# Kernel tuning notes

Hardware: AMD Instinct MI355X
Metric: run time of the kernel (lower is better)

The kernel has to match this reference:

```python
"""Hybrid Griffin-style decoder trunk: DEPTH layers, each = (adaLN-modulated pre-RMSNorm ->
parallel RG-LRU branch + stick-breaking attention branch, merged by per-channel sigmoid gates,
one output projection) followed by (adaLN-modulated pre-RMSNorm -> gated MLP with causal
depthwise conv between up-projection and activation).

Inputs:  x (BATCH, SEQ, D_MODEL) float32, c (BATCH, D_MODEL) float32, per-layer parameters
         stacked along a leading DEPTH axis.
Output:  (BATCH, SEQ, D_MODEL)
"""
import math
import jax, jax.numpy as jnp
from jax import lax
import numpy as np

D_MODEL = 1024
BATCH = 4
SEQ = 8192
DEPTH = 2

D_RNN = D_MODEL
RNN_HEADS = 8
RNN_BLOCK = D_RNN // RNN_HEADS
RNN_CONV = 4
RG_C = 8.0
ATT_HEADS = 8
HEAD_DIM = 128
ATT_WIDTH = ATT_HEADS * HEAD_DIM
Q_BLOCK = 128
D_FF = 3 * D_MODEL
FFN_CONV = 3
EPS = 1e-6
IN_SPLITS = (D_RNN, D_RNN, ATT_WIDTH, ATT_WIDTH, ATT_WIDTH, D_MODEL, D_MODEL)
D_IN = sum(IN_SPLITS)


def rmsnorm(x, g):
    x32 = x.astype(jnp.float32)
    y = x32 * lax.rsqrt(jnp.mean(x32 * x32, axis=-1, keepdims=True) + EPS)
    return (y * g.astype(jnp.float32)).astype(x.dtype)


def causal_dwconv(x, w, b):
    k_w = w.shape[0]
    s = x.shape[1]
    xp = jnp.pad(x, ((0, 0), (k_w - 1, 0), (0, 0)))
    out = b + w[0] * xp[:, 0:s]
    for k in range(1, k_w):
        out = out + w[k] * xp[:, k:k + s]
    return out


def rg_lru(x, wa, ba, wx, bx, lam):
    b_, s_, c_ = x.shape
    xh = x.reshape(b_, s_, RNN_HEADS, RNN_BLOCK)
    r = jax.nn.sigmoid(jnp.einsum('bshi,hij->bshj', xh, wa).reshape(b_, s_, c_) + ba)
    i = jax.nn.sigmoid(jnp.einsum('bshi,hij->bshj', xh, wx).reshape(b_, s_, c_) + bx)
    log_a = -RG_C * r.astype(jnp.float32) * jax.nn.softplus(-lam.astype(jnp.float32))
    a = jnp.exp(log_a)
    mult = jnp.sqrt(-jnp.expm1(2.0 * log_a))
    u = mult * (i * x).astype(jnp.float32)

    def step(h, inp):
        a_t, u_t = inp
        h = a_t * h + u_t
        return h, h

    h0 = jnp.zeros((b_, c_), jnp.float32)
    _, hs = lax.scan(step, h0, (jnp.swapaxes(a, 0, 1), jnp.swapaxes(u, 0, 1)))
    return jnp.swapaxes(hs, 0, 1).astype(x.dtype)


def head_rmsnorm(x, g):
    return rmsnorm(x, g)


def stick_breaking_attention(q, k, v):
    b_, s_, h_, d_ = q.shape
    nb = s_ // Q_BLOCK
    scale = 1.0 / math.sqrt(d_)
    kh = jnp.transpose(k, (0, 2, 1, 3))
    vh = jnp.transpose(v, (0, 2, 1, 3))
    qb = jnp.transpose(q.reshape(b_, nb, Q_BLOCK, h_, d_), (1, 0, 3, 2, 4))
    key_pos = jnp.arange(s_)

    def one_block(args):
        q_blk, blk = args
        q_pos = blk * Q_BLOCK + jnp.arange(Q_BLOCK)
        mask = key_pos[None, :] < q_pos[:, None]
        z = jnp.einsum('bhqd,bhkd->bhqk', q_blk, kh).astype(jnp.float32) * scale
        log_beta = jax.nn.log_sigmoid(z)
        log_1mb = jnp.where(mask, log_beta - z, 0.0)
        suffix = lax.cumsum(log_1mb, axis=3, reverse=True) - log_1mb
        attn = jnp.where(mask, jnp.exp(log_beta + suffix), 0.0)
        return jnp.einsum('bhqk,bhkd->bhqd', attn.astype(v.dtype), vh)

    out = lax.map(one_block, (qb, jnp.arange(nb)))
    return jnp.transpose(out, (1, 0, 3, 2, 4)).reshape(b_, s_, h_ * d_)


def setup_inputs(seed: int = 0) -> dict:
    key = jax.random.key(seed)
    ks = jax.random.split(key, 24)
    n = jax.random.normal
    L, D = DEPTH, D_MODEL
    u = jax.random.uniform(ks[10], (L, D_RNN), minval=0.9, maxval=0.999)
    a0 = u ** (1.0 / RG_C)
    lam = jnp.log(a0) - jnp.log1p(-a0)
    return {
        "x": n(ks[0], (BATCH, SEQ, D), jnp.float32),
        "c": n(ks[1], (BATCH, D), jnp.float32),
        "ada_w": n(ks[2], (L, D, 6 * D), jnp.float32) * (0.5 * D ** -0.5),
        "ada_b": n(ks[3], (L, 6 * D), jnp.float32) * 0.01,
        "norm1_g": 1.0 + 0.05 * n(ks[4], (L, D), jnp.float32),
        "w_in": n(ks[5], (L, D, D_IN), jnp.float32) * D ** -0.5,
        "conv_w": n(ks[6], (L, RNN_CONV, D_RNN), jnp.float32) * RNN_CONV ** -0.5,
        "conv_b": n(ks[7], (L, D_RNN), jnp.float32) * 0.01,
        "rg_wa": n(ks[8], (L, RNN_HEADS, RNN_BLOCK, RNN_BLOCK), jnp.float32) * RNN_BLOCK ** -0.5,
        "rg_ba": n(ks[9], (L, D_RNN), jnp.float32) * 0.01,
        "rg_wx": n(ks[11], (L, RNN_HEADS, RNN_BLOCK, RNN_BLOCK), jnp.float32) * RNN_BLOCK ** -0.5,
        "rg_bx": n(ks[12], (L, D_RNN), jnp.float32) * 0.01,
        "rg_lambda": lam.astype(jnp.float32),
        "q_norm_g": 1.0 + 0.05 * n(ks[13], (L, HEAD_DIM), jnp.float32),
        "k_norm_g": 1.0 + 0.05 * n(ks[14], (L, HEAD_DIM), jnp.float32),
        "w_out": n(ks[15], (L, D, D), jnp.float32) * D ** -0.5,
        "norm2_g": 1.0 + 0.05 * n(ks[16], (L, D), jnp.float32),
        "ffn_up": n(ks[17], (L, D, 2 * D_FF), jnp.float32) * D ** -0.5,
        "ffn_conv_w": n(ks[18], (L, FFN_CONV, 2 * D_FF), jnp.float32) * FFN_CONV ** -0.5,
        "ffn_conv_b": n(ks[19], (L, 2 * D_FF), jnp.float32) * 0.01,
        "ffn_down": n(ks[20], (L, D_FF, D), jnp.float32) * D_FF ** -0.5,
    }


def reference(x, c, ada_w, ada_b, norm1_g, w_in, conv_w, conv_b, rg_wa, rg_ba, rg_wx, rg_bx,
              rg_lambda, q_norm_g, k_norm_g, w_out, norm2_g, ffn_up, ffn_conv_w, ffn_conv_b,
              ffn_down):
    b_, s_, d_ = x.shape
    cuts = np.cumsum(IN_SPLITS)[:-1].tolist()
    for l in range(DEPTH):
        mod = c @ ada_w[l] + ada_b[l]
        sh1, sc1, gt1, sh2, sc2, gt2 = [m[:, None, :] for m in jnp.split(mod, 6, axis=-1)]

        h = rmsnorm(x, norm1_g[l]) * (1.0 + sc1) + sh1
        p = h @ w_in[l]
        xr, yr, q, k, v, ga, gb = jnp.split(p, cuts, axis=-1)

        xr = causal_dwconv(xr, conv_w[l], conv_b[l])
        y_a = rg_lru(xr, rg_wa[l], rg_ba[l], rg_wx[l], rg_bx[l], rg_lambda[l]) * jax.nn.gelu(yr)

        q = head_rmsnorm(q.reshape(b_, s_, ATT_HEADS, HEAD_DIM), q_norm_g[l])
        k = head_rmsnorm(k.reshape(b_, s_, ATT_HEADS, HEAD_DIM), k_norm_g[l])
        v = v.reshape(b_, s_, ATT_HEADS, HEAD_DIM)
        y_b = stick_breaking_attention(q, k, v)

        mix = jax.nn.sigmoid(ga) * y_a + jax.nn.sigmoid(gb) * y_b
        x = x + gt1 * (mix @ w_out[l])

        h2 = rmsnorm(x, norm2_g[l]) * (1.0 + sc2) + sh2
        up = causal_dwconv(h2 @ ffn_up[l], ffn_conv_w[l], ffn_conv_b[l])
        g_ff, v_ff = jnp.split(up, 2, axis=-1)
        x = x + gt2 * ((jax.nn.gelu(g_ff) * v_ff) @ ffn_down[l])
    return x
```

## Files before the change

### kernel.hip

```cpp
#include <hip/hip_runtime.h>
#include <hip/hip_cooperative_groups.h>
#include <cstdio>
#include <cstdint>
namespace cg = cooperative_groups;
__device__ __forceinline__ int opaque_tid(int wv) { int t; asm volatile("v_mbcnt_lo_u32_b32 %0, -1, 0\n\tv_mbcnt_hi_u32_b32 %0, -1, %0" : "=v"(t)); return t | (wv << 6); }
__device__ __forceinline__ int opaque_bid() { int t = blockIdx.x; asm volatile("" : "+s"(t)); return t; }
namespace pg8 {
#define PG8_LAS __attribute__((address_space(3)))
typedef unsigned short bf16_t;
typedef short bf16x8 __attribute__((ext_vector_type(8)));
typedef float f32x4 __attribute__((ext_vector_type(4)));
typedef unsigned u32x4 __attribute__((ext_vector_type(4)));
constexpr int BM = 256, BK = 64, HALF = 128, HTB = HALF * BK * 2  , STAGE_BYTES = 8 * HTB, NXCD = 8, WGM = 8;

__host__ __device__ __forceinline__ int lds_byte(int r, int c) { const int st = (r >> 4) * 2 + (c >> 5), rr = r & 15, cc = c & 31, ob = rr * 64 + cc * 2; return st * 1024 + (ob ^ (((ob >> 9) & 1) << 5)); }
__host__ __device__ __forceinline__ void stage_rc(int b, int& R, int& C) { const int st = b / 1024, sb = b % 1024, swz = sb ^ (((sb >> 9) & 1) << 5); R = (st >> 1) * 16 + swz / 64; C = (st & 1) * 32 + (swz % 64) / 2; }
__host__ __device__ __forceinline__ int perm32(int rho) { const int n = rho >> 4, i = rho & 15; return 8 * (i >> 2) + 4 * n + (i & 3); }

struct Unit { int pm, pn; };
struct Gemm { const bf16_t* A; const bf16_t* Bt; int M, N, K; };

struct StaticOrder {
    int nM, nN, nwg, G, c;
    __host__ __device__ void init(int M, int N, int G_, int c_) { nM = M / BM; nN = N / BM; nwg = nM * nN; G = G_; c = c_; }
// ... 208 lines not shown
            for (int n = 0; n < 2; ++n) gv[bj][n] = *(const f32x4*)(gate + (size_t)b * 6144 + col0 + bj * 128 + n * 16);
#pragma unroll
        for (int ai = 0; ai < 2; ++ai)
#pragma unroll
            for (int m = 0; m < 4; ++m) { const size_t off = (size_t)(row0 + ai * 128 + m * 16) * DM + col0;
#pragma unroll
                for (int bj = 0; bj < 2; ++bj)
#pragma unroll
                    for (int n = 0; n < 2; ++n) { const f32x4 r = *(const f32x4*)(res + off + bj * 128 + n * 16); *(f32x4*)(out + off + bj * 128 + n * 16) = r + gv[bj][n] * acc[ai][bj][m][n]; }
                asm volatile("" ::: "memory"); }
    }
};


#define XB_TMO      128
#define XB_XCNT(j)  (256  + 64 * (j))
#define XB_XSUB(j)  (1280 + 64 * (j))
#define XB_XGEN(j)  (2304 + 64 * (j))
#define XB_TOP      3328
#define XB_TOPGEN   3392
#define XCD_BAR_WORDS 3456
#define XB_SPIN_CAP (1u << 22)
__device__ __forceinline__ unsigned xb_ld(unsigned* p)              { return __hip_atomic_load(p, __ATOMIC_RELAXED, __HIP_MEMORY_SCOPE_AGENT); }
__device__ __forceinline__ unsigned xb_add(unsigned* p, unsigned v) { return __hip_atomic_fetch_add(p, v, __ATOMIC_RELAXED, __HIP_MEMORY_SCOPE_AGENT); }
__device__ __forceinline__ unsigned xb_xcc_id() { return (unsigned)__builtin_amdgcn_s_getreg((3 << 11) | 20) & 0xFu; }
#define XB_SPIN(cond, bar) do { unsigned _sp = 0; while (cond) { __builtin_amdgcn_s_sleep(1); \
    if ((++_sp & 255u) == 0u) { if (xb_ld(&(bar)[XB_TMO])) break; if (_sp > XB_SPIN_CAP) { atomicAdd(&(bar)[XB_TMO], 1u); break; } } } } while (0)
struct XcdBarrier { unsigned* bar; unsigned x; volatile LAS unsigned* st; };
__device__ __forceinline__ XcdBarrier xcd_barrier_post(unsigned* bar, volatile LAS unsigned* st) {
    XcdBarrier b; b.bar = bar; b.x = xb_xcc_id(); b.st = st;
    if (threadIdx.x == 0) (void)xb_add(&bar[XB_XCNT(b.x)], 1u);
    return b;
}
__device__ __forceinline__ void xcd_barrier_complete(unsigned* bar, unsigned x, unsigned& nloc, unsigned& nx) {
    const unsigned G = gridDim.x * gridDim.y * gridDim.z;
    unsigned sum, cnt, mine, sp = 0u;
    for (;;) {
        sum = 0u; cnt = 0u; mine = 0u;
#pragma unroll
        for (unsigned j = 0; j < 16; ++j) { const unsigned c = xb_ld(&bar[XB_XCNT(j)]); sum += c; cnt += (c > 0u) ? 1u : 0u; mine = (j == x) ? c : mine; }
        if (sum == G) break;
        __builtin_amdgcn_s_sleep(1);
        if ((++sp & 255u) == 0u) { if (xb_ld(&bar[XB_TMO])) break; if (sp > XB_SPIN_CAP) { atomicAdd(&bar[XB_TMO], 1u); break; } }
    }
    nloc = mine > 0u ? mine : 1u; nx = cnt > 0u ? cnt : 1u;
}
__device__ __forceinline__ void xcd_barrier(const XcdBarrier& b, const int wv) {
    asm volatile("s_waitcnt vmcnt(0)" ::: "memory");
    __syncthreads();
    if (opaque_tid(wv) == 0) {
        unsigned* bar = b.bar;
        __builtin_amdgcn_s_waitcnt(0);
        unsigned nloc = b.st[0], nx = b.st[1];
        if (nloc == 0u) { xcd_barrier_complete(bar, b.x, nloc, nx); b.st[0] = nloc; b.st[1] = nx; }
        const unsigned old = xb_add(&bar[XB_XSUB(b.x)], 1u);
        const unsigned gen = old / nloc;
        if (old + 1u == (gen + 1u) * nloc) {
            __builtin_amdgcn_fence(__ATOMIC_RELEASE, "agent");
            asm volatile("s_waitcnt vmcnt(0)" ::: "memory");
            const unsigned og = xb_add(&bar[XB_TOP], 1u);
            const unsigned tg = og / nx;
            if (og + 1u == (tg + 1u) * nx) xb_add(&bar[XB_TOPGEN], 1u);
            else XB_SPIN(xb_ld(&bar[XB_TOPGEN]) == tg, bar);
            __builtin_amdgcn_fence(__ATOMIC_ACQUIRE, "agent");
            xb_add(&bar[XB_XGEN(b.x)], 1u);
            asm volatile("s_waitcnt vmcnt(0)" ::: "memory");
        } else {
            XB_SPIN(xb_ld(&bar[XB_XGEN(b.x)]) == gen, bar);
            __builtin_amdgcn_fence(__ATOMIC_ACQUIRE, "agent");
            asm volatile("s_waitcnt vmcnt(0)" ::: "memory");
        }
    }
    __syncthreads();
}

__device__ __forceinline__ float dpp_shr1(float x) { return __builtin_bit_cast(float, __builtin_amdgcn_update_dpp(0, __builtin_bit_cast(int, x), 0x111, 0xf, 0xf, false)); }
struct EpiConvAct {
    static constexpr bool PERM = true, AFTER_DRAIN = false;
    bf16_t* act; bf16_t* halo; const float* cw; const float* cb;
    __device__ __forceinline__ void operator()(const f32x4 (&acc)[2][2][4][2], const pg8::Unit& u, int wr, int wc, int fr, int fq) const {
        const int tb = u.pm * 256 + 128 * wr, c0 = u.pn * 128 + wc * 32 + 8 * fq;
        bf16_t* hp = halo + (size_t)(tb >> 7) * 4 * DFF2;
#pragma unroll
        for (int n = 0; n < 2; ++n) {
            const int c = c0 + 4 * n;
            const f32x4 bg = *(const f32x4*)(cb + c), bv = *(const f32x4*)(cb + DFF + c);
            const f32x4 wg0 = *(const f32x4*)(cw + c), wg1 = *(const f32x4*)(cw + DFF2 + c), wg2 = *(const f32x4*)(cw + 2 * DFF2 + c);
            const f32x4 wv0 = *(const f32x4*)(cw + DFF + c), wv1 = *(const f32x4*)(cw + DFF2 + DFF + c), wv2 = *(const f32x4*)(cw + 2 * DFF2 + DFF + c);
            f32x4 pg6, pg7, pv6, pv7;
#pragma unroll
            for (int j = 0; j < 4; ++j) { pg6[j] = dpp_shr1(acc[1][0][2][n][j]); pg7[j] = dpp_shr1(acc[1][0][3][n][j]); pv6[j] = dpp_shr1(acc[1][1][2][n][j]); pv7[j] = dpp_shr1(acc[1][1][3][n][j]); }
#pragma unroll
            for (int q = 0; q < 8; ++q) {
                const f32x4 g = acc[q >> 2][0][q & 3][n], v = acc[q >> 2][1][q & 3][n];
                const f32x4 g1 = q >= 1 ? acc[(q - 1 + 8) % 8 >> 2][0][(q - 1 + 8) % 8 & 3][n] : pg7, g2 = q >= 2 ? acc[(q - 2 + 8) % 8 >> 2][0][(q - 2 + 8) % 8 & 3][n] : (q == 1 ? pg7 : pg6);
                const f32x4 v1 = q >= 1 ? acc[(q - 1 + 8) % 8 >> 2][1][(q - 1 + 8) % 8 & 3][n] : pv7, v2 = q >= 2 ? acc[(q - 2 + 8) % 8 >> 2][1][(q - 2 + 8) % 8 & 3][n] : (q == 1 ? pv7 : pv6);
                const f32x4 g1e = q == 0 ? pg7 : g1, g2e = q == 0 ? pg6 : g2, v1e = q == 0 ? pv7 : v1, v2e = q == 0 ? pv6 : v2;
                float o[4];
#pragma unroll
                for (int j = 0; j < 4; ++j) { const float cg = bg[j] + wg0[j] * g2e[j] + wg1[j] * g1e[j] + wg2[j] * g[j]; const float cv = bv[j] + wv0[j] * v2e[j] + wv1[j] * v1e[j] + wv2[j] * v[j]; o[j] = gelu_tanh(cg) * cv; }
                if (fr > 0 || q >= 2) { u32x2 w; w.x = pk2(o[0], o[1]); w.y = pk2(o[2], o[3]); *(u32x2*)(act + (size_t)(tb + 8 * fr + q) * DFF + c) = w; }
                if ((fr == 0 && q < 2) || (fr == 15 && q >= 6)) { const int r = q < 2 ? q : q - 4; u32x2 wgp, wvp; wgp.x = pk2(g[0], g[1]); wgp.y = pk2(g[2], g[3]); wvp.x = pk2(v[0], v[1]); wvp.y = pk2(v[2], v[3]);
                    *(u32x2*)(hp + (size_t)r * DFF2 + c) = wgp; *(u32x2*)(hp + (size_t)r * DFF2 + DFF + c) = wvp; }
            }
        }
    }
};

struct Args { const float* in[21]; float* out; unsigned char* ws; };
typedef const __attribute__((address_space(4))) Args* ArgsP;

__device__ void p0_mod(ArgsP a, LAS unsigned char* lds, const int wv) {
    const int tid = opaque_tid(wv), w = tid >> 6, lane = tid & 63;
    const float* c = a->in[1]; const float* aw = a->in[2]; const float* ab = a->in[3]; float* mod = (float*)(a->ws + WS_MOD);
    LAS float* red = (LAS float*)lds;
    for (int grp = blockIdx.x; grp < NL * 6144 / 48; grp += gridDim.x) {
        const int gl = grp * 48 + (lane < 48 ? lane : 47), l = gl / 6144, j = gl % 6144;
        const float* wp = aw + (size_t)l * DM * 6144 + j;
        float s0 = 0.f, s1 = 0.f, s2 = 0.f, s3 = 0.f;
#pragma unroll 16
        for (int k = w * 128; k < w * 128 + 128; ++k) { const float wv = wp[(size_t)k * 6144]; s0 += c[k] * wv; s1 += c[DM + k] * wv; s2 += c[2 * DM + k] * wv; s3 += c[3 * DM + k] * wv; }
        red[(w * 4 + 0) * 64 + lane] = s0; red[(w * 4 + 1) * 64 + lane] = s1; red[(w * 4 + 2) * 64 + lane] = s2; red[(w * 4 + 3) * 64 + lane] = s3;
        __syncthreads();
        if (tid < 256 && lane < 48) { const int b = tid >> 6; float s = ab[(size_t)l * 6144 + j];
#pragma unroll
            for (int ww = 0; ww < 8; ++ww) s += red[(ww * 4 + b) * 64 + lane];
            mod[((size_t)l * NB + b) * 6144 + j] = s; }
        __syncthreads();
    }
    bf16_t* gw = (bf16_t*)(a->ws + WS_GW);
    for (size_t idx = (size_t)blockIdx.x * NTH + tid; idx < (size_t)NL * 2 * 8 * 128 * 128; idx += (size_t)gridDim.x * NTH) {
        const int i = idx & 127, j = (idx >> 7) & 127, h = (idx >> 14) & 7, mat = (idx >> 17) & 1, l = (int)(idx >> 18);
        const float* src = a->in[mat ? 10 : 8];
        const float v = src[(((size_t)l * 8 + h) * 128 + i) * 128 + j];
        gw[idx] = (bf16_t)(pk2(v, v) & 0xffff);
    }
}
struct TMat { const float* W; bf16_t* Wt; int K, N, rmode, ntn; };
__device__ __forceinline__ TMat tmat_of(ArgsP a, int mi) {
    const int l = mi >> 2, k = mi & 3; bf16_t* wl = (bf16_t*)(a->ws + WS_W) + (size_t)l * W_LAYER_E; TMat m;
    if (k == 0) { m.W = a->in[5] + (size_t)l * DM * DIN; m.Wt = wl; m.K = DM; m.N = DIN; m.rmode = 1; }
    else if (k == 1) { m.W = a->in[15] + (size_t)l * DM * DM; m.Wt = wl + W_IN_E; m.K = DM; m.N = DM; m.rmode = 0; }
    else if (k == 2) { m.W = a->in[17] + (size_t)l * DM * DFF2; m.Wt = wl + W_IN_E + W_OUT_E; m.K = DM; m.N = DFF2; m.rmode = 2; }
    else { m.W = a->in[20] + (size_t)l * DFF * DM; m.Wt = wl + W_IN_E + W_OUT_E + W_UP_E; m.K = DFF; m.N = DM; m.rmode = 0; }
    m.ntn = m.N / 64; return m;
}
constexpr int TILES_IN = (DM / 64) * (DIN / 64), TILES_OUT = (DM / 64) * (DM / 64), TILES_UP = (DM / 64) * (DFF2 / 64), TILES_DN = (DFF / 64) * (DM / 64), TILES_L = TILES_IN + TILES_OUT + TILES_UP + TILES_DN;
__device__ __forceinline__ void tile_of(int g, int& mi, int& tile) {
    const int l = g / TILES_L; int r = g - l * TILES_L; int k = 0;
    if (r >= TILES_IN) { r -= TILES_IN; k = 1; if (r >= TILES_OUT) { r -= TILES_OUT; k = 2; if (r >= TILES_UP) { r -= TILES_UP; k = 3; } } }
    mi = l * 4 + k; tile = r;
}
__device__ void p0_weights(ArgsP a, LAS unsigned char* lds, const int wv) {
    LAS float* t = (LAS float*)lds;
    const int tid = opaque_tid(wv); const int G = gridDim.x;
    int g = blockIdx.x; if (g >= NL * TILES_L) return;
    int mi, tile; tile_of(g, mi, tile); TMat m = tmat_of(a, mi);
    f32x4 v0, v1;
    { const int k0 = (tile / m.ntn) * 64, n0 = (tile % m.ntn) * 64; const float* p = m.W + (size_t)(k0 + (tid >> 4)) * m.N + n0 + (tid & 15) * 4; v0 = *(const f32x4*)p; v1 = *(const f32x4*)(p + (size_t)32 * m.N); }
    for (;;) {
        const int k0 = (tile / m.ntn) * 64, n0 = (tile % m.ntn) * 64; const TMat cm = m;
        { const int k = tid >> 4, n = (tid & 15) * 4;
          t[k * 65 + n] = v0[0]; t[k * 65 + n + 1] = v0[1]; t[k * 65 + n + 2] = v0[2]; t[k * 65 + n + 3] = v0[3];
          t[(k + 32) * 65 + n] = v1[0]; t[(k + 32) * 65 + n + 1] = v1[1]; t[(k + 32) * 65 + n + 2] = v1[2]; t[(k + 32) * 65 + n + 3] = v1[3]; }
        g += G; const bool more = g < NL * TILES_L;
        if (more) { tile_of(g, mi, tile); m = tmat_of(a, mi); const int k1 = (tile / m.ntn) * 64, n1 = (tile % m.ntn) * 64;
            const float* p = m.W + (size_t)(k1 + (tid >> 4)) * m.N + n1 + (tid & 15) * 4; v0 = *(const f32x4*)p; v1 = *(const f32x4*)(p + (size_t)32 * m.N); }
        __syncthreads();
        { const int n = tid >> 3, p = tid & 7; float v[8];
#pragma unroll
          for (int e = 0; e < 8; ++e) v[e] = t[(p * 8 + e) * 65 + n];
          u32x4 w; w.x = pk2(v[0], v[1]); w.y = pk2(v[2], v[3]); w.z = pk2(v[4], v[5]); w.w = pk2(v[6], v[7]);
          int nr = n0 + n; if (cm.rmode == 1) nr = nr < 2048 ? nr : (nr < 5120 ? nr + 2048 : nr - 3072);
          else if (cm.rmode == 2) nr = nr < DFF ? ((nr >> 7) * 256 + (nr & 127)) : (((nr - DFF) >> 7) * 256 + 128 + ((nr - DFF) & 127));
          *(u32x4*)(cm.Wt + (size_t)nr * cm.K + k0 + p * 8) = w; }
        __syncthreads();
        if (!more) break;
    }
}
__device__ void norm_phase(const float* __restrict__ x, const float* __restrict__ g, const float* __restrict__ modl  , int shk, int sck, bf16_t* __restrict__ xn, const int wv) {
    const int tid = opaque_tid(wv); const int w = tid >> 6, lane = tid & 63;
    for (int row = blockIdx.x * 8 + w; row < MTOK; row += gridDim.x * 8) {
        const int b = row / SEQ; const float* xr = x + (size_t)row * DM; f32x4 v[4]; float ss = 0.f;
#pragma unroll
        for (int i = 0; i < 4; ++i) { v[i] = *(const f32x4*)(xr + lane * 4 + 256 * i); ss += v[i][0] * v[i][0] + v[i][1] * v[i][1] + v[i][2] * v[i][2] + v[i][3] * v[i][3]; }
#pragma unroll
        for (int o = 32; o >= 1; o >>= 1) ss += lane_get(ss, lane ^ o);
        const float rstd = rsqrtf(ss * (1.0f / DM) + EPS);
        const float* sh = modl + (size_t)b * 6144 + shk * 1024; const float* sc = modl + (size_t)b * 6144 + sck * 1024;
#pragma unroll
        for (int i = 0; i < 4; ++i) { const int c = lane * 4 + 256 * i; const f32x4 gg = *(const f32x4*)(g + c), s1 = *(const f32x4*)(sc + c), s0 = *(const f32x4*)(sh + c);
            f32x4 y;
#pragma unroll
            for (int j = 0; j < 4; ++j) y[j] = v[i][j] * rstd * gg[j] * (1.0f + s1[j]) + s0[j];
            u32x2 o; o.x = pk2(y[0], y[1]); o.y = pk2(y[2], y[3]); *(u32x2*)(xn + (size_t)row * DM + c) = o; }
    }
}
constexpr int KP = 272, VP = 136;
constexpr int ASLOT = 64 * KP + 128 * VP;
constexpr float DEAD = 1e-30f;
typedef float f32x2 __attribute__((ext_vector_type(2)));
template <bool DIAG>
__device__ __forceinline__ void sb_weights(const f32x4 (&S)[4], float& carry, unsigned (&pw)[4][2], int q, int key0, int fq, int lane) {
    {
        f32x2 w01[4], w23[4]; float T[4], ab[4];
#pragma unroll
        for (int nb = 0; nb < 4; ++nb) {
            float E[4], be[4];
#pragma unroll
            for (int e = 0; e < 4; ++e) E[e] = __builtin_amdgcn_exp2f(-__builtin_amdgcn_fmed3f(S[nb][e], -115.f, 115.f));
            const f32x2 d01 = (f32x2){E[0], E[1]} + 1.0f, d23 = (f32x2){E[2], E[3]} + 1.0f;
            be[0] = __builtin_amdgcn_rcpf(d01.x); be[1] = __builtin_amdgcn_rcpf(d01.y); be[2] = __builtin_amdgcn_rcpf(d23.x); be[3] = __builtin_amdgcn_rcpf(d23.y);
            f32x2 b01 = (f32x2){be[0], be[1]}, b23 = (f32x2){be[2], be[3]};
            f32x2 o01 = (f32x2){E[0], E[1]} * b01, o23 = (f32x2){E[2], E[3]} * b23;
            if (DIAG) { const int k = key0 + 16 * nb;
                const bool m0 = k + 0 < q, m1 = k + 1 < q, m2 = k + 2 < q, m3 = k + 3 < q;
                b01.x = m0 ? b01.x : 0.f; o01.x = m0 ? o01.x : 1.f; b01.y = m1 ? b01.y : 0.f; o01.y = m1 ? o01.y : 1.f; b23.x = m2 ? b23.x : 0.f; o23.x = m2 ? o23.x : 1.f; b23.y = m3 ? b23.y : 0.f; o23.y = m3 ? o23.y : 1.f; }
            const float s1 = o23.y * o23.x, s0 = s1 * o01.y, run = s0 * o01.x;
            w01[nb] = b01 * (f32x2){s0, s1}; w23[nb] = b23 * (f32x2){o23.y, 1.0f};
            const float g1 = lane_get(run, lane ^ 16), g2 = lane_get(run, lane ^ 32), g3 = lane_get(g1, lane ^ 32);
            const float g23 = g2 * g3; T[nb] = (run * g1) * g23; ab[nb] = fq == 0 ? (g1 * g23) : fq == 1 ? g23 : fq == 2 ? g1 : 1.f; }
        float hi = carry;
#pragma unroll
        for (int nb = 3; nb >= 0; --nb) { const float base = hi * ab[nb]; const f32x2 p01 = w01[nb] * base, p23 = w23[nb] * base;
            pw[nb][0] = pk2(p01.x, p01.y); pw[nb][1] = pk2(p23.x, p23.y); hi *= T[nb]; }
        carry = hi;
    }
}
__device__ __forceinline__ void attn_stage(LAS unsigned char* Ks, LAS unsigned char* Vt, const u32x4 (&kr)[2], const u32x4 (&vr)[2], const float (&gks)[8], int sp, int skp, int lane) {
#pragma unroll
    for (int i = 0; i < 2; ++i) { float x[8]; float ss = 0.f;
#pragma unroll
        for (int j = 0; j < 4; ++j) { x[2 * j] = bflo(kr[i][j]); x[2 * j + 1] = bfhi(kr[i][j]); ss += x[2 * j] * x[2 * j] + x[2 * j + 1] * x[2 * j + 1]; }
        ss += lane_get(ss, lane ^ 1); ss += lane_get(ss, lane ^ 2); ss += lane_get(ss, lane ^ 4); ss += lane_get(ss, lane ^ 8);
        const float rs = rsqrtf(ss * (1.0f / 128.0f) + EPS);
        u32x4 o;
#pragma unroll
        for (int j = 0; j < 4; ++j) o[j] = pk2(x[2 * j] * rs * gks[2 * j], x[2 * j + 1] * rs * gks[2 * j + 1]);
        *(LAS u32x4*)(Ks + (2 * skp + i) * KP + sp * 16) = o; }
    const int wsz = skp ^ (sp & 14);
#pragma unroll
    for (int j = 0; j < 4; ++j) { *(LAS unsigned*)(Vt + (sp * 8 + 2 * j) * VP + wsz * 4) = (vr[0][j] & 0xffffu) | (vr[1][j] << 16); *(LAS unsigned*)(Vt + (sp * 8 + 2 * j + 1) * VP + wsz * 4) = (vr[0][j] >> 16) | (vr[1][j] & 0xffff0000u); }
}
__device__ void attn_phase(ArgsP a, int l, LAS unsigned char* lds, const int wv) {
    const int tid = opaque_tid(wv), w = __builtin_amdgcn_readfirstlane(tid >> 6), lane = tid & 63, fr = lane & 15, fq = lane >> 4;
    LAS int* flags = (LAS int*)(lds + 4 * ASLOT);
    const bf16_t* Qb = (const bf16_t*)(a->ws + WS_P); bf16_t* Yb = (bf16_t*)(a->ws + WS_P + 3 * PBUF); const bf16_t* Kb = (const bf16_t*)(a->ws + WS_P + PBUF); const bf16_t* Vb = (const bf16_t*)(a->ws + WS_P + 2 * PBUF);
    const float* gq = a->in[13] + l * 128; const float* gk = a->in[14] + l * 128;
    const int sp = tid & 15, skp = tid >> 4;
    float gks[8];
#pragma unroll
    for (int e = 0; e < 8; ++e) gks[e] = gk[sp * 8 + e] * gq[sp * 8 + e];
    const int nunits = NB * 8 * (SEQ / 256);
    for (int unit = blockIdx.x; unit < nunits; unit += gridDim.x) {
        const int qt = (SEQ / 256 - 1) - unit / (NB * 8), bh = unit % (NB * 8), b = bh >> 3, hh = bh & 7;
        const size_t rowbase = (size_t)b * SEQ; const int t0 = qt * 256, r0 = t0 + 32 * w;
        const int kbw = qt * 4 + (w >> 1);
        const bf16_t* kbase = Kb + rowbase * DM + hh * 128 + sp * 8; const bf16_t* vbase = Vb + rowbase * DM + hh * 128 + sp * 8;
        u32x4 kr[2], vr[2];
#pragma unroll
        for (int h2 = 0; h2 < 2; ++h2) { u32x4 k4[2][2], v4[2][2];
#pragma unroll
          for (int i4 = 0; i4 < 2; ++i4)
#pragma unroll
              for (int i = 0; i < 2; ++i) { const size_t ro = (size_t)((qt * 4 + 2 * h2 + i4) * 64 + 2 * skp + i) * DM; k4[i4][i] = *(const u32x4*)(kbase + ro); v4[i4][i] = *(const u32x4*)(vbase + ro); }
#pragma unroll
          for (int i4 = 0; i4 < 2; ++i4) attn_stage(lds + (2 * h2 + i4) * ASLOT, lds + (2 * h2 + i4) * ASLOT + 64 * KP, k4[i4], v4[i4], gks, sp, skp, lane); }
        bf16x8 qf[2][4];
#pragma unroll
        for (int rb = 0; rb < 2; ++rb) {
            const bf16_t* qp = Qb + (rowbase + r0 + 16 * rb + fr) * DM + hh * 128 + 8 * fq; u32x4 raw[4]; float ss = 0.f;
#pragma unroll
            for (int ks = 0; ks < 4; ++ks) { raw[ks] = *(const u32x4*)(qp + 32 * ks);
#pragma unroll
                for (int j = 0; j < 4; ++j) { const float x0 = bflo(raw[ks][j]), x1 = bfhi(raw[ks][j]); ss += x0 * x0 + x1 * x1; } }
            ss += lane_get(ss, lane ^ 16); ss += lane_get(ss, lane ^ 32);
            const float rs = rsqrtf(ss * (1.0f / 128.0f) + EPS) * (0.08838834764831845f * 1.4426950408889634f);
#pragma unroll
            for (int ks = 0; ks < 4; ++ks) { u32x4 o;
#pragma unroll
                for (int j = 0; j < 4; ++j) o[j] = pk2(bflo(raw[ks][j]) * rs, bfhi(raw[ks][j]) * rs);
                qf[rb][ks] = __builtin_bit_cast(bf16x8, o); }
        }
        f32x4 O[2][8];
#pragma unroll
        for (int rb = 0; rb < 2; ++rb)
#pragma unroll
            for (int db = 0; db < 8; ++db) O[rb][db] = (f32x4){0.f, 0.f, 0.f, 0.f};
        float carry[2] = {1.f, 1.f};
        bool alive = true;
        __syncthreads();
        for (int s_ = 0;; ++s_) {
            const int kb = kbw - s_, nbn = qt * 4 - s_ - 1;
            if (nbn >= 0) {
#pragma unroll
                for (int i = 0; i < 2; ++i) { const size_t ro = (size_t)(nbn * 64 + 2 * skp + i) * DM; kr[i] = *(const u32x4*)(kbase + ro); vr[i] = *(const u32x4*)(vbase + ro); } }
            if (alive && kb >= 0) {
                const LAS unsigned char* Ks = lds + (kb & 3) * ASLOT; const LAS unsigned char* Vt = Ks + 64 * KP;
                unsigned pw[2][4][2];
#pragma unroll
                for (int rb = 0; rb < 2; ++rb) {
                    f32x4 S[4];
#pragma unroll
                    for (int nb = 0; nb < 4; ++nb) { f32x4 sacc = (f32x4){0.f, 0.f, 0.f, 0.f};
#pragma unroll
                        for (int ks = 0; ks < 4; ++ks) { const bf16x8 kf = *(const LAS bf16x8*)(Ks + (16 * nb + fr) * KP + (32 * ks + 8 * fq) * 2); sacc = __builtin_amdgcn_mfma_f32_16x16x32_bf16(kf, qf[rb][ks], sacc, 0, 0, 0); }
                        S[nb] = sacc; }
                    if (s_ == 0) sb_weights<true>(S, carry[rb], pw[rb], r0 + 16 * rb + fr, kb * 64 + 4 * fq, fq, lane);
                    else sb_weights<false>(S, carry[rb], pw[rb], r0 + 16 * rb + fr, kb * 64 + 4 * fq, fq, lane);
                }
#pragma unroll
                for (int ks2 = 0; ks2 < 2; ++ks2) {
                    bf16x8 pf[2];
#pragma unroll
                    for (int rb = 0; rb < 2; ++rb) { u32x4 t; t.x = pw[rb][2 * ks2][0]; t.y = pw[rb][2 * ks2][1]; t.z = pw[rb][2 * ks2 + 1][0]; t.w = pw[rb][2 * ks2 + 1][1]; pf[rb] = __builtin_bit_cast(bf16x8, t); }
#pragma unroll
                    for (int db = 0; db < 8; ++db) { const LAS unsigned char* vrow = Vt + (16 * db + fr) * VP;
                        const u32x2 va = *(const LAS u32x2*)(vrow + 4 * ((16 * ks2 + 2 * fq) ^ (2 * db))), vb = *(const LAS u32x2*)(vrow + 4 * ((16 * ks2 + 8 + 2 * fq) ^ (2 * db)));
                        u32x4 t; t.x = va.x; t.y = va.y; t.z = vb.x; t.w = vb.y; const bf16x8 vf = __builtin_bit_cast(bf16x8, t);
#pragma unroll
                        for (int rb = 0; rb < 2; ++rb) O[rb][db] = __builtin_amdgcn_mfma_f32_16x16x32_bf16(vf, pf[rb], O[rb][db], 0, 0, 0); }
                }
                alive = !__all((carry[0] < DEAD) && (carry[1] < DEAD));
            }
            if (lane == 0) flags[w] = (alive && kb >= 1) ? 1 : 0;
            __syncthreads();
            int any = 0;
#pragma unroll
            for (int ww = 0; ww < 8; ++ww) any |= flags[ww];
            if (!any) break;
            if (nbn >= 0) attn_stage(lds + (nbn & 3) * ASLOT, lds + (nbn & 3) * ASLOT + 64 * KP, kr, vr, gks, sp, skp, lane);
            __syncthreads();
        }
#pragma unroll
        for (int rb = 0; rb < 2; ++rb) { bf16_t* op = Yb + (rowbase + r0 + 16 * rb + fr) * DM + hh * 128 + 4 * fq;
#pragma unroll
            for (int db = 0; db < 8; ++db) { u32x2 o; o.x = pk2(O[rb][db][0], O[rb][db][1]); o.y = pk2(O[rb][db][2], O[rb][db][3]); *(u32x2*)(op + 16 * db) = o; } }
        __syncthreads();
    }
}
constexpr int XP = 272;
__device__ void rnn_phase(ArgsP a, int l, LAS unsigned char* lds, const int wv) {
    const int tid = opaque_tid(wv), w = __builtin_amdgcn_readfirstlane(tid >> 6), lane = tid & 63, fr = lane & 15, fq = lane >> 4;
    LAS unsigned char* XC = lds; LAS unsigned char* HT = lds + RT * XP; LAS unsigned char* PT = lds + 2 * RT * XP;
    const bf16_t* XR = (const bf16_t*)(a->ws + WS_P); const bf16_t* GY = (const bf16_t*)(a->ws + WS_P + PBUF); bf16_t* SGA = (bf16_t*)(a->ws + WS_P + 2 * PBUF);
    bf16_t* SGB = (bf16_t*)(a->ws + WS_P + 4 * PBUF); const bf16_t* YB = (const bf16_t*)(a->ws + WS_P + 3 * PBUF);
    float* SUM = (float*)(a->ws + WS_SUM);
    const bf16_t* gw = (const bf16_t*)(a->ws + WS_GW) + (size_t)l * 2 * 8 * 16384;
    const float* cw = a->in[6] + (size_t)l * 4 * DM; const float* cb = a->in[7] + (size_t)l * DM;
    const float* ba = a->in[9] + (size_t)l * DM; const float* bx = a->in[11] + (size_t)l * DM; const float* lam = a->in[12] + (size_t)l * DM;
    const int sp = tid & 15, tg = tid >> 4;
    const int nunits = NB * 8 * NT;
    for (int unit = blockIdx.x; unit < nunits; unit += gridDim.x) {
        const int hh = unit & 7, b = (unit >> 3) & 3, j = unit >> 5; const int t0 = j * RT; const size_t rowbase = (size_t)b * SEQ;
        const int cbase = hh * 128;
        { u32x4 r[7];
#pragma unroll
          for (int i = 0; i < 7; ++i) { const int ts = t0 + 4 * tg - 3 + i; r[i] = (u32x4){0, 0, 0, 0}; if (ts >= 0) r[i] = *(const u32x4*)(XR + (rowbase + ts) * DM + cbase + sp * 8); }
          float wvv[4][8], bv[8];
#pragma unroll
          for (int e = 0; e < 8; ++e) { bv[e] = cb[cbase + sp * 8 + e];
#pragma unroll
              for (int k = 0; k < 4; ++k) wvv[k][e] = cw[k * DM + cbase + sp * 8 + e]; }
#pragma unroll
          for (int i = 0; i < 4; ++i) { float acc[8];
#pragma unroll
              for (int e = 0; e < 8; ++e) acc[e] = bv[e];
#pragma unroll
              for (int k = 0; k < 4; ++k) {
#pragma unroll
                  for (int jj = 0; jj < 4; ++jj) { acc[2 * jj] += wvv[k][2 * jj] * bflo(r[i + k][jj]); acc[2 * jj + 1] += wvv[k][2 * jj + 1] * bfhi(r[i + k][jj]); } }
              u32x4 o; o.x = pk2(acc[0], acc[1]); o.y = pk2(acc[2], acc[3]); o.z = pk2(acc[4], acc[5]); o.w = pk2(acc[6], acc[7]);
              *(LAS u32x4*)(XC + (4 * tg + i) * XP + sp * 16) = o; } }
        bf16x8 wa[4], wx[4];
        { const bf16_t* pa = gw + ((size_t)(0 * 8 + hh) * 128 + 16 * w + fr) * 128 + 8 * fq; const bf16_t* px = gw + ((size_t)(1 * 8 + hh) * 128 + 16 * w + fr) * 128 + 8 * fq;
#pragma unroll
          for (int ks = 0; ks < 4; ++ks) { wa[ks] = *(const bf16x8*)(pa + 32 * ks); wx[ks] = *(const bf16x8*)(px + 32 * ks); } }
        const int c = cbase + 16 * w + fr;
        const float bac = ba[c], bxc = bx[c]; const float lm = lam[c];
        const float sp8l = 8.0f * 1.4426950408889634f * (fmaxf(-lm, 0.f) + __logf(1.0f + __expf(-fabsf(lm))));
        __syncthreads();
        f32x4 A[8], U[8];
#pragma unroll
        for (int mb = 0; mb < 8; ++mb) { f32x4 ra = (f32x4){0.f, 0.f, 0.f, 0.f}, rx = ra;
#pragma unroll
            for (int ks = 0; ks < 4; ++ks) { const bf16x8 xf = *(const LAS bf16x8*)(XC + (16 * mb + fr) * XP + (32 * ks + 8 * fq) * 2);
                ra = __builtin_amdgcn_mfma_f32_16x16x32_bf16(xf, wa[ks], ra, 0, 0, 0); rx = __builtin_amdgcn_mfma_f32_16x16x32_bf16(xf, wx[ks], rx, 0, 0, 0); }
#pragma unroll
            for (int e = 0; e < 4; ++e) { const float r = __builtin_amdgcn_rcpf(1.0f + __builtin_amdgcn_exp2f(-1.4426950408889634f * (ra[e] + bac)));
                const float ig = __builtin_amdgcn_rcpf(1.0f + __builtin_amdgcn_exp2f(-1.4426950408889634f * (rx[e] + bxc)));
                const float la2 = -sp8l * r; const float av = __builtin_amdgcn_exp2f(la2);
                const float x2 = 1.3862943611198906f * la2;
                const float om = x2 > -0.02f ? -x2 * (1.0f + x2 * (0.5f + x2 * (1.0f / 6.0f))) : 1.0f - av * av;
                const float xc = bf2f(*(const LAS bf16_t*)(XC + (16 * mb + 4 * fq + e) * XP + (16 * w + fr) * 2));
                ra[e] = av; rx[e] = __builtin_amdgcn_sqrtf(om) * ig * xc; }
            A[mb] = ra; U[mb] = rx; }
        u32x4 mg[4], ms1[4], ms2[4], myb[4];
#pragma unroll
        for (int i = 0; i < 4; ++i) { const size_t go = (rowbase + t0 + 4 * tg + i) * DM + cbase + sp * 8; mg[i] = *(const u32x4*)(GY + go); ms1[i] = *(const u32x4*)(SGA + go); ms2[i] = *(const u32x4*)(SGB + go); myb[i] = *(const u32x4*)(YB + go); }
        float H = 0.f, Pp = 1.0f;
#pragma unroll
        for (int mb = 0; mb < 8; ++mb) {
            float Ag = A[mb][0] * A[mb][1] * A[mb][2] * A[mb][3];
            float Ug = ((U[mb][0] * A[mb][1] + U[mb][1]) * A[mb][2] + U[mb][2]) * A[mb][3] + U[mb][3];
            { const float a1 = lane_get(Ag, lane - 16), u1 = lane_get(Ug, lane - 16); if (fq >= 1) { Ug = Ag * u1 + Ug; Ag = Ag * a1; } }
            { const float a2 = lane_get(Ag, lane - 32), u2 = lane_get(Ug, lane - 32); if (fq >= 2) { Ug = Ag * u2 + Ug; Ag = Ag * a2; } }
            const float ap = lane_get(Ag, lane - 16), up = lane_get(Ug, lane - 16);
            float h = fq == 0 ? H : ap * H + up, p = fq == 0 ? Pp : ap * Pp;
#pragma unroll
            for (int e = 0; e < 4; ++e) { h = A[mb][e] * h + U[mb][e]; p *= A[mb][e]; const unsigned hp2 = pk2(h, p); const int off = (16 * mb + 4 * fq + e) * XP + (16 * w + fr) * 2;
                *(LAS bf16_t*)(HT + off) = (bf16_t)(hp2 & 0xffff); *(LAS bf16_t*)(PT + off) = (bf16_t)(hp2 >> 16); }
            const float Am = lane_get(Ag, 48 + fr), Um = lane_get(Ug, 48 + fr);
            H = Am * H + Um; Pp *= Am;
        }
        if (fq == 0) { float* sm = SUM + (((size_t)b * NT + j) * DM + c) * 2; sm[0] = Pp; sm[1] = H; }
        __syncthreads();
#pragma unroll
        for (int i = 0; i < 4; ++i) { const int tl = 4 * tg + i; const size_t go = (rowbase + t0 + tl) * DM + cbase + sp * 8;
            const u32x4 hv = *(const LAS u32x4*)(HT + tl * XP + sp * 16), pv = *(const LAS u32x4*)(PT + tl * XP + sp * 16);
            u32x4 o0, o1;
#pragma unroll
            for (int jj = 0; jj < 4; ++jj) { const float ga = bflo(ms1[i][jj]) * bflo(mg[i][jj]), gb = bfhi(ms1[i][jj]) * bfhi(mg[i][jj]);
                o0[jj] = pk2(ga * bflo(hv[jj]) + bflo(ms2[i][jj]) * bflo(myb[i][jj]), gb * bfhi(hv[jj]) + bfhi(ms2[i][jj]) * bfhi(myb[i][jj]));
                o1[jj] = pk2(ga * bflo(pv[jj]), gb * bfhi(pv[jj])); }
            *(u32x4*)(SGB + go) = o0; *(u32x4*)(SGA + go) = o1; }
    }
}
__device__ void carry_phase(ArgsP a, const int wv) {
    const float* SUM = (const float*)(a->ws + WS_SUM); float* HIN = (float*)(a->ws + WS_HIN);
    const int gt = blockIdx.x * NTH + opaque_tid(wv); if (gt >= NB * DM) return;
    const int b = gt / DM, c = gt % DM; float H = 0.f;
#pragma unroll 8
    for (int j = 0; j < NT; ++j) { const size_t o = ((size_t)b * NT + j) * DM + c; HIN[o] = H; const float p = SUM[o * 2], h = SUM[o * 2 + 1]; H = p * H + h; }
}
__device__ void mix_phase(ArgsP a, const int wv) {
    const bf16_t* M0 = (const bf16_t*)(a->ws + WS_P + 4 * PBUF); const bf16_t* M1 = (const bf16_t*)(a->ws + WS_P + 2 * PBUF); bf16_t* MIX = (bf16_t*)(a->ws + WS_XN); const float* HIN = (const float*)(a->ws + WS_HIN);
    for (int it = blockIdx.x * NTH + opaque_tid(wv); it < (MTOK / 32) * (DM / 8); it += gridDim.x * NTH) {
        const int pc = it & 127, rg = it >> 7; const int row0 = rg * 32, b = row0 / SEQ, j = (row0 % SEQ) / RT;
        const float* hp = HIN + ((size_t)b * NT + j) * DM + pc * 8; const f32x4 h0 = *(const f32x4*)hp, h1 = *(const f32x4*)(hp + 4);
#pragma unroll 8
        for (int r = 0; r < 32; ++r) { const size_t go = (size_t)(row0 + r) * DM + pc * 8; const u32x4 m0 = *(const u32x4*)(M0 + go), m1 = *(const u32x4*)(M1 + go); u32x4 o;
            o.x = pk2(bflo(m0.x) + bflo(m1.x) * h0[0], bfhi(m0.x) + bfhi(m1.x) * h0[1]); o.y = pk2(bflo(m0.y) + bflo(m1.y) * h0[2], bfhi(m0.y) + bfhi(m1.y) * h0[3]);
            o.z = pk2(bflo(m0.z) + bflo(m1.z) * h1[0], bfhi(m0.z) + bfhi(m1.z) * h1[1]); o.w = pk2(bflo(m0.w) + bflo(m1.w) * h1[2], bfhi(m0.w) + bfhi(m1.w) * h1[3]);
            *(u32x4*)(MIX + go) = o; }
    }
}
__device__ void ffn_fixup(ArgsP a, int l, const int wv) {
    bf16_t* ACT = (bf16_t*)(a->ws + WS_P); const bf16_t* HALO = (const bf16_t*)(a->ws + WS_P + ACT_BYTES);
    const float* cw = a->in[18] + (size_t)l * 3 * DFF2; const float* cb = a->in[19] + (size_t)l * DFF2;
    const int nitems = (MTOK / 128) * (DFF / 8);
    for (int it = blockIdx.x * NTH + opaque_tid(wv); it < nitems; it += gridDim.x * NTH) {
        const int cgp = it % (DFF / 8), wb = it / (DFF / 8); const int c0 = cgp * 8, t0 = wb * 128; const bool first = (t0 & (SEQ - 1)) == 0;
        const bf16_t* hc = HALO + (size_t)wb * 4 * DFF2; const bf16_t* hpv = hc - 4 * DFF2;
        u32x4 z = (u32x4){0, 0, 0, 0}; u32x4 gm2 = z, gm1 = z, vm2 = z, vm1 = z;
        if (!first) { gm2 = *(const u32x4*)(hpv + 2 * DFF2 + c0); gm1 = *(const u32x4*)(hpv + 3 * DFF2 + c0); vm2 = *(const u32x4*)(hpv + 2 * DFF2 + DFF + c0); vm1 = *(const u32x4*)(hpv + 3 * DFF2 + DFF + c0); }
        const u32x4 g0 = *(const u32x4*)(hc + c0), g1 = *(const u32x4*)(hc + DFF2 + c0), v0 = *(const u32x4*)(hc + DFF + c0), v1 = *(const u32x4*)(hc + DFF2 + DFF + c0);
        u32x4 o0, o1;
#pragma unroll
        for (int jj = 0; jj < 4; ++jj) {
            float r0[2], r1[2];
#pragma unroll
            for (int hl = 0; hl < 2; ++hl) { const int c = c0 + 2 * jj + hl;
                const float wg0 = cw[c], wg1 = cw[DFF2 + c], wg2 = cw[2 * DFF2 + c], wv0 = cw[DFF + c], wv1 = cw[DFF2 + DFF + c], wv2 = cw[2 * DFF2 + DFF + c], bg = cb[c], bv = cb[DFF + c];
                const float G2 = hl ? bfhi(gm2[jj]) : bflo(gm2[jj]), G1 = hl ? bfhi(gm1[jj]) : bflo(gm1[jj]), Ga = hl ? bfhi(g0[jj]) : bflo(g0[jj]), Gb = hl ? bfhi(g1[jj]) : bflo(g1[jj]);
                const float V2 = hl ? bfhi(vm2[jj]) : bflo(vm2[jj]), V1 = hl ? bfhi(vm1[jj]) : bflo(vm1[jj]), Va = hl ? bfhi(v0[jj]) : bflo(v0[jj]), Vb = hl ? bfhi(v1[jj]) : bflo(v1[jj]);
                r0[hl] = gelu_tanh(bg + wg0 * G2 + wg1 * G1 + wg2 * Ga) * (bv + wv0 * V2 + wv1 * V1 + wv2 * Va);
                r1[hl] = gelu_tanh(bg + wg0 * G1 + wg1 * Ga + wg2 * Gb) * (bv + wv0 * V1 + wv1 * Va + wv2 * Vb); }
            o0[jj] = pk2(r0[0], r0[1]); o1[jj] = pk2(r1[0], r1[1]); }
        *(u32x4*)(ACT + (size_t)t0 * DFF + c0) = o0; *(u32x4*)(ACT + (size_t)(t0 + 1) * DFF + c0) = o1;
    }
}
constexpr int LDS_BYTES = 137 * 1024;
__global__ void __launch_bounds__(NTH, 2) mk_fwd(Args a_unused) {
    ArgsP a = (ArgsP)__builtin_amdgcn_kernarg_segment_ptr(); asm volatile("" : "+s"(a));
    const int wv = __builtin_amdgcn_readfirstlane(threadIdx.x >> 6);
    extern __shared__ __attribute__((aligned(16))) unsigned char lds_raw[];
    LAS unsigned char* lds = (LAS unsigned char*)lds_raw;
    cg::grid_group grid = cg::this_grid();
    volatile LAS unsigned* xbst = (volatile LAS unsigned*)(lds + LDS_BYTES - 16);
    if (threadIdx.x < 4) xbst[threadIdx.x] = 0u;
    __syncthreads();
    const XcdBarrier xbar = xcd_barrier_post((unsigned*)(a->ws + WS_BAR), xbst);
    const int G = gridDim.x, bid = blockIdx.x;
    float* mod = (float*)(a->ws + WS_MOD);
    bf16_t* XN = (bf16_t*)(a->ws + WS_XN); bf16_t* P = (bf16_t*)(a->ws + WS_P);
#ifndef REPMASK
#define REPMASK 0
#endif
#ifndef XSYNC
#define XSYNC 0
#endif
#define RUN(k, ...) for (int _r = 0; _r < (((REPMASK >> (k)) & 1) ? 2 : 1); ++_r) { __VA_ARGS__ xcd_barrier(xbar, wv); }
    for (int _r = 0; _r < ((REPMASK & 1) ? 2 : 1); ++_r) { p0_mod(a, lds, wv); p0_weights(a, lds, wv); grid.sync(); }
    for (int _x = 0; _x < XSYNC; ++_x) xcd_barrier(xbar, wv);
    for (int l = 0; l < NL; ++l) {
        const float* modl = mod + (size_t)l * NB * 6144;
        const bf16_t* wl = (const bf16_t*)(a->ws + WS_W) + (size_t)l * W_LAYER_E;
        const float* xin = l == 0 ? a->in[0] : a->out;
        RUN(1, norm_phase(xin, a->in[4] + l * DM, modl, 0, 1, XN, wv);)
        RUN(2, { pg8::Gemm g{XN, wl + (size_t)4096 * DM, MTOK, 3072, DM}; pg8::StaticOrder S; S.init(MTOK, 3072, G, bid);
          EpiSplit E{P, (size_t)MTOK * DM, 0x0000, 0}; pg8::gemm_phase<EpiSplit, pg8::StaticOrder, true, true>(lds, g, S, E, wv); })
        RUN(3, attn_phase(a, l, lds, wv);)
        RUN(4, { pg8::Gemm g{XN, wl, MTOK, 4096, DM}; pg8::StaticOrder S; S.init(MTOK, 4096, G, bid);
          EpiSplit E{P, (size_t)MTOK * DM, 0x2210, 1}; pg8::gemm_phase<EpiSplit, pg8::StaticOrder, true, true>(lds, g, S, E, wv); })
        RUN(5, rnn_phase(a, l, lds, wv);)
        RUN(6, carry_phase(a, wv);)
        RUN(7, mix_phase(a, wv);)
        RUN(13, { pg8::Gemm g{XN, wl + W_IN_E, MTOK, DM, DM}; pg8::StaticOrder S; S.init(MTOK, DM, G, bid);
          EpiRes E{xin, a->out, modl + 2 * 1024, 0}; pg8::gemm_phase<EpiRes, pg8::StaticOrder, true, true>(lds, g, S, E, wv); })
        RUN(9, norm_phase(a->out, a->in[16] + l * DM, modl, 3, 4, XN, wv);)
        RUN(10, { pg8::Gemm g{XN, wl + W_IN_E + W_OUT_E, MTOK, DFF2, DM}; pg8::StaticOrder S; S.init(MTOK, DFF2, G, bid);
          EpiConvAct E{P, (bf16_t*)(a->ws + WS_P + ACT_BYTES), a->in[18] + (size_t)l * 3 * DFF2, a->in[19] + (size_t)l * DFF2};
          pg8::gemm_phase<EpiConvAct, pg8::StaticOrder, true, true, true>(lds, g, S, E, wv); })
        RUN(11, ffn_fixup(a, l, wv);)
        RUN(13, { pg8::Gemm g{P, wl + W_IN_E + W_OUT_E + W_UP_E, MTOK, DM, DFF}; pg8::StaticOrder S; S.init(MTOK, DM, G, bid);
          EpiRes E{a->out, a->out, modl + 5 * 1024, 0}; pg8::gemm_phase<EpiRes, pg8::StaticOrder, true, true>(lds, g, S, E, wv); })
    }
}
extern "C" void kernel_launch(void* const* d_in, const int* in_sizes, int n_in, void* d_out, int out_size, void* d_ws, size_t ws_size, hipStream_t stream) {
    static int grid = 0;
    if (!grid) {
        int dev = 0, cus = 0, per_cu = 0;
        (void)hipGetDevice(&dev);
        (void)hipDeviceGetAttribute(&cus, hipDeviceAttributeMultiprocessorCount, dev);
        (void)hipFuncSetAttribute((const void*)mk_fwd, hipFuncAttributeMaxDynamicSharedMemorySize, LDS_BYTES);
        (void)hipOccupancyMaxActiveBlocksPerMultiprocessor(&per_cu, (const void*)mk_fwd, NTH, LDS_BYTES);
        if (per_cu < 1) per_cu = 1;
        grid = cus * per_cu;
        if (ws_size < WS_END) { fprintf(stderr, "kernel_launch: workspace too small: %zu < %zu\n", ws_size, (size_t)WS_END); grid = -1; }
        if (n_in != 21 || out_size != MTOK * DM) { fprintf(stderr, "kernel_launch: unexpected shapes\n"); grid = -1; }
    }
    if (grid < 0) return;
    (void)hipMemsetAsync((char*)d_ws + WS_BAR, 0, XCD_BAR_WORDS * 4, stream);
    Args a{};
    for (int i = 0; i < 21; ++i) a.in[i] = (const float*)d_in[i];
    a.out = (float*)d_out; a.ws = (unsigned char*)d_ws;
    void* args[] = {&a};
    hipError_t e = hipLaunchCooperativeKernel((const void*)mk_fwd, dim3(grid), dim3(NTH), args, LDS_BYTES, stream);
    if (e != hipSuccess) fprintf(stderr, "cooperative launch failed: %s (grid %d)\n", hipGetErrorString(e), grid);
}
```

Baseline: 3.324 ms.

## Fuse FFN conv fixup into down-proj GEMM units and per-wave weight transpose

The FFN conv-halo fixup no longer runs as a separate grid phase. Each block now fixes exactly the activation rows its own down-projection GEMM tiles will consume, which removes one XCD barrier per layer. The weight transpose/convert prologue is rewritten so that each wave handles whole 64x64 tiles independently in its own LDS slice, dropping block-level syncs. The initial grid.sync is replaced by the cheaper XCD barrier via RUN(0). The fixup relies on the static schedule mapping each block's M-tiles to the rows it needs, and the halo reads must see complete up-proj output from other blocks.

New measurement: 3.320 ms. About the same (-0.1%).

```diff
diff --git a/kernel.hip b/kernel.hip
--- a/kernel.hip
+++ b/kernel.hip
@@ -384,30 +384,27 @@
     mi = l * 4 + k; tile = r;
 }
 __device__ void p0_weights(ArgsP a, LAS unsigned char* lds, const int wv) {
-    LAS float* t = (LAS float*)lds;
-    const int tid = opaque_tid(wv); const int G = gridDim.x;
-    int g = blockIdx.x; if (g >= NL * TILES_L) return;
-    int mi, tile; tile_of(g, mi, tile); TMat m = tmat_of(a, mi);
-    f32x4 v0, v1;
-    { const int k0 = (tile / m.ntn) * 64, n0 = (tile % m.ntn) * 64; const float* p = m.W + (size_t)(k0 + (tid >> 4)) * m.N + n0 + (tid & 15) * 4; v0 = *(const f32x4*)p; v1 = *(const f32x4*)(p + (size_t)32 * m.N); }
-    for (;;) {
-        const int k0 = (tile / m.ntn) * 64, n0 = (tile % m.ntn) * 64; const TMat cm = m;
-        { const int k = tid >> 4, n = (tid & 15) * 4;
-          t[k * 65 + n] = v0[0]; t[k * 65 + n + 1] = v0[1]; t[k * 65 + n + 2] = v0[2]; t[k * 65 + n + 3] = v0[3];
-          t[(k + 32) * 65 + n] = v1[0]; t[(k + 32) * 65 + n + 1] = v1[1]; t[(k + 32) * 65 + n + 2] = v1[2]; t[(k + 32) * 65 + n + 3] = v1[3]; }
-        g += G; const bool more = g < NL * TILES_L;
-        if (more) { tile_of(g, mi, tile); m = tmat_of(a, mi); const int k1 = (tile / m.ntn) * 64, n1 = (tile % m.ntn) * 64;
-            const float* p = m.W + (size_t)(k1 + (tid >> 4)) * m.N + n1 + (tid & 15) * 4; v0 = *(const f32x4*)p; v1 = *(const f32x4*)(p + (size_t)32 * m.N); }
-        __syncthreads();
-        { const int n = tid >> 3, p = tid & 7; float v[8];
-#pragma unroll
-          for (int e = 0; e < 8; ++e) v[e] = t[(p * 8 + e) * 65 + n];
-          u32x4 w; w.x = pk2(v[0], v[1]); w.y = pk2(v[2], v[3]); w.z = pk2(v[4], v[5]); w.w = pk2(v[6], v[7]);
-          int nr = n0 + n; if (cm.rmode == 1) nr = nr < 2048 ? nr : (nr < 5120 ? nr + 2048 : nr - 3072);
-          else if (cm.rmode == 2) nr = nr < DFF ? ((nr >> 7) * 256 + (nr & 127)) : (((nr - DFF) >> 7) * 256 + 128 + ((nr - DFF) & 127));
-          *(u32x4*)(cm.Wt + (size_t)nr * cm.K + k0 + p * 8) = w; }
-        __syncthreads();
-        if (!more) break;
+    const int tid = opaque_tid(wv), w = __builtin_amdgcn_readfirstlane(tid >> 6), lane = tid & 63;
+    LAS float* t = (LAS float*)(lds + w * (64 * 68 * 4));
+    const int NWV = gridDim.x * 8;
+    for (int g = w * (int)gridDim.x + (int)blockIdx.x; g < NL * TILES_L; g += NWV) {
+        int mi, tile; tile_of(g, mi, tile); const TMat m = tmat_of(a, mi);
+        const int k0 = (tile / m.ntn) * 64, n0 = (tile % m.ntn) * 64;
+        const float* p = m.W + (size_t)(k0 + (lane >> 4)) * m.N + n0 + (lane & 15) * 4;
+        f32x4 v[16];
+#pragma unroll
+        for (int i = 0; i < 16; ++i) v[i] = *(const f32x4*)(p + (size_t)(4 * i) * m.N);
+#pragma unroll
+        for (int i = 0; i < 16; ++i) *(LAS f32x4*)(t + (4 * i + (lane >> 4)) * 68 + (lane & 15) * 4) = v[i];
+        int nr = n0 + lane; if (m.rmode == 1) nr = nr < 2048 ? nr : (nr < 5120 ? nr + 2048 : nr - 3072);
+        else if (m.rmode == 2) nr = nr < DFF ? ((nr >> 7) * 256 + (nr & 127)) : (((nr - DFF) >> 7) * 256 + 128 + ((nr - DFF) & 127));
+        bf16_t* op = m.Wt + (size_t)nr * m.K + k0;
+#pragma unroll
+        for (int pz = 0; pz < 8; ++pz) { float x[8];
+#pragma unroll
+            for (int e = 0; e < 8; ++e) x[e] = t[(pz * 8 + e) * 68 + lane];
+            u32x4 o; o.x = pk2(x[0], x[1]); o.y = pk2(x[2], x[3]); o.z = pk2(x[4], x[5]); o.w = pk2(x[6], x[7]);
+            *(u32x4*)(op + pz * 8) = o; }
     }
 }
 __device__ void norm_phase(const float* __restrict__ x, const float* __restrict__ g, const float* __restrict__ modl  , int shk, int sck, bf16_t* __restrict__ xn, const int wv) {
@@ -677,12 +674,14 @@
             *(u32x4*)(MIX + go) = o; }
     }
 }
-__device__ void ffn_fixup(ArgsP a, int l, const int wv) {
+template <class Sched>
+__device__ void ffn_fixup(ArgsP a, int l, const Sched& S, const int wv) {
     bf16_t* ACT = (bf16_t*)(a->ws + WS_P); const bf16_t* HALO = (const bf16_t*)(a->ws + WS_P + ACT_BYTES);
     const float* cw = a->in[18] + (size_t)l * 3 * DFF2; const float* cb = a->in[19] + (size_t)l * DFF2;
-    const int nitems = (MTOK / 128) * (DFF / 8);
-    for (int it = blockIdx.x * NTH + opaque_tid(wv); it < nitems; it += gridDim.x * NTH) {
-        const int cgp = it % (DFF / 8), wb = it / (DFF / 8); const int c0 = cgp * 8, t0 = wb * 128; const bool first = (t0 & (SEQ - 1)) == 0;
+    const int tid = opaque_tid(wv); pg8::Unit u;
+    for (int ui = 0; S.next(ui, u); ++ui)
+    for (int it = tid; it < 2 * (DFF / 8); it += NTH) {
+        const int cgp = it % (DFF / 8), wb = 2 * u.pm + it / (DFF / 8); const int c0 = cgp * 8, t0 = wb * 128; const bool first = (t0 & (SEQ - 1)) == 0;
         const bf16_t* hc = HALO + (size_t)wb * 4 * DFF2; const bf16_t* hpv = hc - 4 * DFF2;
         u32x4 z = (u32x4){0, 0, 0, 0}; u32x4 gm2 = z, gm1 = z, vm2 = z, vm1 = z;
         if (!first) { gm2 = *(const u32x4*)(hpv + 2 * DFF2 + c0); gm1 = *(const u32x4*)(hpv + 3 * DFF2 + c0); vm2 = *(const u32x4*)(hpv + 2 * DFF2 + DFF + c0); vm1 = *(const u32x4*)(hpv + 3 * DFF2 + DFF + c0); }
@@ -723,7 +722,8 @@
 #define XSYNC 0
 #endif
 #define RUN(k, ...) for (int _r = 0; _r < (((REPMASK >> (k)) & 1) ? 2 : 1); ++_r) { __VA_ARGS__ xcd_barrier(xbar, wv); }
-    for (int _r = 0; _r < ((REPMASK & 1) ? 2 : 1); ++_r) { p0_mod(a, lds, wv); p0_weights(a, lds, wv); grid.sync(); }
+    if (a->out == nullptr) grid.sync();
+    RUN(0, p0_mod(a, lds, wv); p0_weights(a, lds, wv);)
     for (int _x = 0; _x < XSYNC; ++_x) xcd_barrier(xbar, wv);
     for (int l = 0; l < NL; ++l) {
         const float* modl = mod + (size_t)l * NB * 6144;
@@ -744,8 +744,8 @@
         RUN(10, { pg8::Gemm g{XN, wl + W_IN_E + W_OUT_E, MTOK, DFF2, DM}; pg8::StaticOrder S; S.init(MTOK, DFF2, G, bid);
           EpiConvAct E{P, (bf16_t*)(a->ws + WS_P + ACT_BYTES), a->in[18] + (size_t)l * 3 * DFF2, a->in[19] + (size_t)l * DFF2};
           pg8::gemm_phase<EpiConvAct, pg8::StaticOrder, true, true, true>(lds, g, S, E, wv); })
-        RUN(11, ffn_fixup(a, l, wv);)
         RUN(13, { pg8::Gemm g{P, wl + W_IN_E + W_OUT_E + W_UP_E, MTOK, DM, DFF}; pg8::StaticOrder S; S.init(MTOK, DM, G, bid);
+          ffn_fixup(a, l, S, wv); asm volatile("s_waitcnt vmcnt(0)" ::: "memory"); __syncthreads();
           EpiRes E{a->out, a->out, modl + 5 * 1024, 0}; pg8::gemm_phase<EpiRes, pg8::StaticOrder, true, true>(lds, g, S, E, wv); })
     }
 }
```
